# Performance work log

Hardware: AMD Instinct MI355X
Metric: run time of the kernel (lower is better)

## Reference

```python
import math
import jax, jax.numpy as jnp
from jax import lax
import numpy as np

D_MODEL = 1024
BATCH = 4
SEQ = 4096
DEPTH = 2

PLE_DIM = 256
HEAD_DIM = 64
ROPE_THETA = 10000.0
Q_BLOCK = 128
NEG = -1e30
BIG = 1e30
EPS = 1e-6
H_A = 8
W_A = H_A * HEAD_DIM
FORGET_BIAS_MEAN = 4.0
H_B = 8
G_B = 2
W_B = H_B * HEAD_DIM
KV_B = G_B * HEAD_DIM
L_CMP = 32
CMP_STRIDE = 16
CMP_HIDDEN = 256
L_SEL = 64
TOP_N = 16
SEL_Q_BLOCK = 64
WINDOW = 512
H_C = 4
DH_C = HEAD_DIM
W_C = H_C * 2 * DH_C
N_BRANCH = 3
SPLIT_SIZES = (W_A, W_A, W_A, H_A, W_A,
               W_B, KV_B, KV_B, KV_B, KV_B, KV_B, KV_B, 3 * H_B, W_B,
               2 * H_C * DH_C, 2 * H_C * DH_C, W_C, W_C,
               N_BRANCH * D_MODEL)
N_IN = sum(SPLIT_SIZES)


def rmsnorm(x, g):
    xf = x.astype(jnp.float32)
    y = xf * lax.rsqrt(jnp.mean(xf * xf, axis=-1, keepdims=True) + EPS)
    return (y * g.astype(jnp.float32)).astype(x.dtype)


def rope(t, positions):
    half = t.shape[-1] // 2
    inv_freq = ROPE_THETA ** (-jnp.arange(half, dtype=jnp.float32) / half)
    ang = positions.astype(jnp.float32)[:, :, None, None] * inv_freq
    cos, sin = jnp.cos(ang), jnp.sin(ang)
    tf = t.astype(jnp.float32)
    t1, t2 = tf[..., :half], tf[..., half:]
    return jnp.concatenate([t1 * cos - t2 * sin, t2 * cos + t1 * sin], axis=-1).astype(t.dtype)


def split_cols(proj):
    points = np.cumsum(np.array(SPLIT_SIZES))[:-1].tolist()
    return jnp.split(proj, points, axis=-1)


def forgetting_attention(q, k, v, logf):
    B, S, H, Dh = q.shape
    nb = S // Q_BLOCK
    scale = Dh ** -0.5
    c = jnp.cumsum(logf, axis=1)
    c_keys = c.transpose(0, 2, 1)
    q_blocks = q.reshape(B, nb, Q_BLOCK, H, Dh).transpose(1, 0, 2, 3, 4)
    c_blocks = c.reshape(B, nb, Q_BLOCK, H).transpose(1, 0, 3, 2)
    kpos = jnp.arange(S)

    def block(args):
        n, qi, ci = args
        s = jnp.einsum('bqhd,bkhd->bhqk', qi, k, preferred_element_type=jnp.float32) * scale
        s = s + ci[..., None] - c_keys[:, :, None, :]
        qpos = n * Q_BLOCK + jnp.arange(Q_BLOCK)
        mask = kpos[None, :] <= qpos[:, None]
        prob = jax.nn.softmax(jnp.where(mask, s, NEG), axis=-1)
        return jnp.einsum('bhqk,bkhd->bqhd', prob.astype(v.dtype), v)

    out = lax.map(block, (jnp.arange(nb), q_blocks, c_blocks))
    return out.transpose(1, 0, 2, 3, 4).reshape(B, S, H, Dh)


def compress_blocks(t, pe, w1, b1, w2):
    B, S, G, Dh = t.shape
    n_c = (S - L_CMP) // CMP_STRIDE + 1
    idx = jnp.arange(n_c)[:, None] * CMP_STRIDE + jnp.arange(L_CMP)[None, :]
    blocks = t[:, idx] + pe[None, None, :, None, :]
    flat = blocks.transpose(0, 1, 3, 2, 4).reshape(B, n_c, G, L_CMP * Dh)
    hid = jax.nn.silu(flat @ w1 + b1)
    return hid @ w2


def nsa_attention(q, q_rot, k_cmp, v_cmp, k_sel, v_sel, k_win, v_win, gates):
    B, S, H, Dh = q.shape
    G = k_sel.shape[2]
    hpg = H // G
    scale = Dh ** -0.5
    n_c = k_cmp.shape[1]
    n_sel = S // L_SEL
    top_n = min(TOP_N, n_sel)
    t = jnp.arange(S)

    qg = q.reshape(B, S, G, hpg, Dh)
    s_c = jnp.einsum('bsghd,bcgd->bghsc', qg, k_cmp, preferred_element_type=jnp.float32) * scale
    c_end = jnp.arange(n_c) * CMP_STRIDE + L_CMP - 1
    mask_c = c_end[None, :] <= t[:, None]
    p_c = jax.nn.softmax(jnp.where(mask_c, s_c, NEG), axis=-1) * mask_c
    o_cmp = jnp.einsum('bghsc,bcgd->bsghd', p_c.astype(v_cmp.dtype), v_cmp).reshape(B, S, H, Dh)

    c_start = jnp.arange(n_c) * CMP_STRIDE
    j_start = jnp.arange(n_sel) * L_SEL
    cover = ((c_start[:, None] < j_start[None, :] + L_SEL)
             & (c_start[:, None] + L_CMP > j_start[None, :])).astype(jnp.float32)
    imp = jnp.einsum('bghsc,cj->bgsj', p_c, cover)
    jj = jnp.arange(n_sel)[None, :]
    tb = (t // L_SEL)[:, None]
    valid = jj <= tb
    forced = (jj == 0) | (jj == tb) | (jj == tb - 1)
    score = jnp.where(forced, BIG, jnp.where(valid, imp, -BIG))
    _, sel_idx = lax.top_k(score, top_n)

    ks_blk = k_sel.reshape(B, n_sel, L_SEL, G, Dh).transpose(0, 3, 1, 2, 4)
    vs_blk = v_sel.reshape(B, n_sel, L_SEL, G, Dh).transpose(0, 3, 1, 2, 4)
    nqb = S // SEL_Q_BLOCK
    q_sb = q_rot.reshape(B, nqb, SEL_Q_BLOCK, G, hpg, Dh).transpose(1, 0, 3, 2, 4, 5)
    idx_sb = sel_idx.reshape(B, G, nqb, SEL_Q_BLOCK, top_n).transpose(2, 0, 1, 3, 4)
    bi = jnp.arange(B)[:, None, None, None]
    gi = jnp.arange(G)[None, :, None, None]

    def sel_block(args):
        n, qi, ii = args
        kg = ks_blk[bi, gi, ii]
        vg = vs_blk[bi, gi, ii]
        s = jnp.einsum('bgqhd,bgqnld->bghqnl', qi, kg, preferred_element_type=jnp.float32) * scale
        kpos = ii[..., None] * L_SEL + jnp.arange(L_SEL)
        qpos = n * SEL_Q_BLOCK + jnp.arange(SEL_Q_BLOCK)
        mask = kpos <= qpos[None, None, :, None, None]
        s = jnp.where(mask[:, :, None], s, NEG).reshape(B, G, hpg, SEL_Q_BLOCK, top_n * L_SEL)
        prob = jax.nn.softmax(s, axis=-1).reshape(B, G, hpg, SEL_Q_BLOCK, top_n, L_SEL)
        return jnp.einsum('bghqnl,bgqnld->bqghd', prob.astype(vg.dtype), vg)

    o_sel = lax.map(sel_block, (jnp.arange(nqb), q_sb, idx_sb))
    o_sel = o_sel.transpose(1, 0, 2, 3, 4, 5).reshape(B, S, H, Dh)

    kw_pad = jnp.pad(k_win, ((0, 0), (WINDOW, 0), (0, 0), (0, 0)))
    vw_pad = jnp.pad(v_win, ((0, 0), (WINDOW, 0), (0, 0), (0, 0)))
    nwb = S // Q_BLOCK
    q_wb = q_rot.reshape(B, nwb, Q_BLOCK, G, hpg, Dh).transpose(1, 0, 2, 3, 4, 5)
    ii_ = jnp.arange(Q_BLOCK)[:, None]
    jw = jnp.arange(Q_BLOCK + WINDOW)[None, :]
    band = (jw > ii_) & (jw <= ii_ + WINDOW)

    def win_block(args):
        n, qi = args
        kk = lax.dynamic_slice_in_dim(kw_pad, n * Q_BLOCK, Q_BLOCK + WINDOW, axis=1)
        vv = lax.dynamic_slice_in_dim(vw_pad, n * Q_BLOCK, Q_BLOCK + WINDOW, axis=1)
        s = jnp.einsum('bqghd,bkgd->bghqk', qi, kk, preferred_element_type=jnp.float32) * scale
        mask = band & (n * Q_BLOCK + jw - WINDOW >= 0)
        prob = jax.nn.softmax(jnp.where(mask, s, NEG), axis=-1)
        return jnp.einsum('bghqk,bkgd->bqghd', prob.astype(vv.dtype), vv)

    o_win = lax.map(win_block, (jnp.arange(nwb), q_wb))
    o_win = o_win.transpose(1, 0, 2, 3, 4, 5).reshape(B, S, H, Dh)

    return gates[..., 0:1] * o_cmp + gates[..., 1:2] * o_sel + gates[..., 2:3] * o_win


def differential_attention(q, k, v, lam, lam_init, subln_g):
    B, S, H, _, Dh = q.shape
    nb = S // Q_BLOCK
    scale = Dh ** -0.5
    q_blocks = q.reshape(B, nb, Q_BLOCK, H, 2, Dh).transpose(1, 0, 2, 3, 4, 5)
    kpos = jnp.arange(S)

    def block(args):
        n, qi = args
        s = jnp.einsum('bqhmd,bkhmd->bhmqk', qi, k, preferred_element_type=jnp.float32) * scale
        qpos = n * Q_BLOCK + jnp.arange(Q_BLOCK)
        mask = kpos[None, :] <= qpos[:, None]
        prob = jax.nn.softmax(jnp.where(mask, s, NEG), axis=-1)
        w = prob[:, :, 0] - lam * prob[:, :, 1]
        return jnp.einsum('bhqk,bkhe->bqhe', w.astype(v.dtype), v)

    out = lax.map(block, (jnp.arange(nb), q_blocks))
    out = out.transpose(1, 0, 2, 3, 4).reshape(B, S, H, 2 * Dh)
    return rmsnorm(out, subln_g) * (1.0 - lam_init)


def setup_inputs(seed: int = 0) -> dict:
    key = jax.random.key(seed)
    ks = jax.random.split(key, 24)
    f32 = jnp.float32

    def nrm(k, shape, scale):
        return jax.random.normal(k, shape, f32) * scale

    x = nrm(ks[0], (BATCH, SEQ, D_MODEL), 1.0)
    p = nrm(ks[1], (DEPTH, BATCH, SEQ, PLE_DIM), 1.0)
    offset = jax.random.randint(ks[2], (BATCH, 1), 0, 1024, dtype=jnp.int32)
    positions = offset + jnp.arange(SEQ, dtype=jnp.int32)[None, :]
    return {
        'x': x,
        'p': p,
        'positions': positions,
        'norm_g': 1.0 + nrm(ks[3], (DEPTH, D_MODEL), 0.02),
        'w_in': nrm(ks[4], (DEPTH, D_MODEL, N_IN), D_MODEL ** -0.5),
        'b_forget': FORGET_BIAS_MEAN + nrm(ks[5], (DEPTH, H_A), 0.5),
        'cmp_pe_k': nrm(ks[6], (DEPTH, L_CMP, HEAD_DIM), 0.1),
        'cmp_w1_k': nrm(ks[7], (DEPTH, L_CMP * HEAD_DIM, CMP_HIDDEN), (L_CMP * HEAD_DIM) ** -0.5),
        'cmp_b1_k': nrm(ks[8], (DEPTH, CMP_HIDDEN), 0.01),
        'cmp_w2_k': nrm(ks[9], (DEPTH, CMP_HIDDEN, HEAD_DIM), CMP_HIDDEN ** -0.5),
        'cmp_pe_v': nrm(ks[10], (DEPTH, L_CMP, HEAD_DIM), 0.1),
        'cmp_w1_v': nrm(ks[11], (DEPTH, L_CMP * HEAD_DIM, CMP_HIDDEN), (L_CMP * HEAD_DIM) ** -0.5),
        'cmp_b1_v': nrm(ks[12], (DEPTH, CMP_HIDDEN), 0.01),
        'cmp_w2_v': nrm(ks[13], (DEPTH, CMP_HIDDEN, HEAD_DIM), CMP_HIDDEN ** -0.5),
        'diff_lam': nrm(ks[14], (DEPTH, 4, DH_C), 0.1),
        'diff_subln_g': 1.0 + nrm(ks[15], (DEPTH, 2 * DH_C), 0.02),
        'w_br_a': nrm(ks[16], (DEPTH, W_A, D_MODEL), W_A ** -0.5),
        'w_br_b': nrm(ks[17], (DEPTH, W_B, D_MODEL), W_B ** -0.5),
        'w_br_c': nrm(ks[18], (DEPTH, W_C, D_MODEL), W_C ** -0.5),
        'w_out': nrm(ks[19], (DEPTH, D_MODEL, D_MODEL), D_MODEL ** -0.5),
        'w_ple': nrm(ks[20], (DEPTH, PLE_DIM, D_MODEL), PLE_DIM ** -0.5),
        'w_ple_gate': nrm(ks[21], (DEPTH, D_MODEL, D_MODEL), D_MODEL ** -0.5),
        'final_g': 1.0 + nrm(ks[22], (D_MODEL,), 0.02),
    }


def reference(x, p, positions, norm_g, w_in, b_forget, cmp_pe_k, cmp_w1_k, cmp_b1_k, cmp_w2_k,
              cmp_pe_v, cmp_w1_v, cmp_b1_v, cmp_w2_v, diff_lam, diff_subln_g,
              w_br_a, w_br_b, w_br_c, w_out, w_ple, w_ple_gate, final_g):
    B, S, D = x.shape
    for i in range(DEPTH):
        h = rmsnorm(x, norm_g[i])
        proj = jnp.einsum('bsd,dn->bsn', h, w_in[i])
        (qa, ka, va, fa, za,
         qb, kcb, vcb, ksb, vsb, kwb, vwb, gb, zb,
         qc, kc, vc, zc, mg) = split_cols(proj)

        logf = jax.nn.log_sigmoid(fa.astype(jnp.float32) + b_forget[i].astype(jnp.float32))
        ya = forgetting_attention(qa.reshape(B, S, H_A, HEAD_DIM), ka.reshape(B, S, H_A, HEAD_DIM),
                                  va.reshape(B, S, H_A, HEAD_DIM), logf)
        ya = ya.reshape(B, S, W_A) * jax.nn.silu(za)

# ... rest of the reference not shown
```

## Files before the change

kernel.hip:

```cpp
#include <hip/hip_runtime.h>
#include <hip/hip_cooperative_groups.h>
#include <cstdio>
#include <cstdint>

typedef unsigned short bf16;
typedef short bf16x8 __attribute__((ext_vector_type(8)));
typedef float f32x4 __attribute__((ext_vector_type(4)));
typedef float f32x16 __attribute__((ext_vector_type(16)));
typedef unsigned u32x4 __attribute__((ext_vector_type(4)));
typedef unsigned u32x2 __attribute__((ext_vector_type(2)));

constexpr int BATCH = 4, SEQ = 4096, DM = 1024, M = BATCH * SEQ, DEPTH = 2, NIN = 8992, NP = 6144;
constexpr float EPS = 1e-6f;
constexpr float LOG2E = 1.4426950408889634f;
constexpr float C2 = 0.125f * LOG2E;
constexpr size_t MiB = 1u << 20;
constexpr size_t OFF_CTL = 0;
constexpr size_t OFF_WIN = 1 * MiB, OFF_WMG = 13 * MiB, OFF_WBR = 19 * MiB, OFF_CW1 = 22 * MiB, OFF_CW2 = 24 * MiB, OFF_CB1 = 24 * MiB + 128 * 1024;
constexpr size_t OFF_WOUT = 25 * MiB, OFF_WPG = 29 * MiB, OFF_WPL = 33 * MiB;
constexpr size_t OFF_XB = 34 * MiB, OFF_ZA = 66 * MiB, OFF_ZB = 82 * MiB, OFF_ZC = 98 * MiB;
constexpr size_t OFF_COS = 114 * MiB, OFF_SIN = 116 * MiB, OFF_PB = 118 * MiB;
constexpr size_t OFF_LOGF = 134 * MiB, OFF_CF = 134 * MiB + 512 * 1024, OFF_GATES = 135 * MiB, OFF_SSP = 136 * MiB + 512 * 1024;
constexpr size_t OFF_KCMP = 136 * MiB + 768 * 1024, OFF_VCMP = 137 * MiB, OFF_SELM = 137 * MiB + 256 * 1024;
constexpr size_t OFF_QA = 139 * MiB, OFF_KA = 155 * MiB, OFF_VA = 171 * MiB, OFF_QB = 187 * MiB, OFF_QC = 203 * MiB, OFF_KC = 219 * MiB, OFF_VC = 235 * MiB;
// ... 626 lines not shown
    for (int r = 0; r < 16; ++r) { p0[r] = __builtin_amdgcn_exp2f(p0[r]); p1[r] = __builtin_amdgcn_exp2f(p1[r]); ls += p0[r] + p1[r]; }
    st.l += ls;
    bf16x8 pf[4]; pack_p(pf, p0, p1);
    LGKM_WAIT0();
    pv2(st.o[0], st.o[1], vf, pf);
    if constexpr (NDB == 4) { v_issue<2>(vf, vaddr); LGKM_WAIT0(); pv2(st.o[2], st.o[3], vf, pf); }
    return moved;
}
__device__ __forceinline__ void pv_only2(f32x16 (&o)[2], unsigned vaddr, const f32x16& p0, const f32x16& p1) {
    VFr vf; v_issue<0>(vf, vaddr); bf16x8 pf[4]; pack_p(pf, p0, p1); LGKM_WAIT0(); pv2(o[0], o[1], vf, pf);
}

__device__ __forceinline__ void fox_unit(unsigned char* lds, unsigned char* ws, int bh, int qb, int dry = 0) {
    int tid_o = threadIdx.x; asm volatile("" : "+v"(tid_o));
    const int tid = tid_o, lane = tid & 63, wid = __builtin_amdgcn_readfirstlane(tid >> 6), r32 = lane & 31, hi = lane >> 5;
    const unsigned lds0 = (unsigned)(uintptr_t)lds;
    const lds_cptr L = (lds_cptr)lds;
    const int qrow = 256 * qb + 32 * wid + r32, wrow0 = 256 * qb + 32 * wid;
    const int NTl = 4 * (qb + 1);
    const char* Kg = (const char*)(ws + OFF_KA) + (size_t)bh * 524288 + wid * 1024 + lane * 16;
    const char* Vg = (const char*)(ws + OFF_VA) + (size_t)bh * 524288 + wid * 1024 + lane * 16;
    const char* Cg = (const char*)(ws + OFF_CF) + (size_t)bh * 16384 + lane * 4;
    const unsigned kdst = (unsigned)__builtin_amdgcn_readfirstlane(lds0 + A_KRING + wid * 1024), vdst = (unsigned)__builtin_amdgcn_readfirstlane(lds0 + A_VRING + wid * 1024),
                   cdst = (unsigned)__builtin_amdgcn_readfirstlane(lds0 + A_CFRING + wid * 256);
#define FOX_DMA(t, slot) do { glds16(Kg + (size_t)(t) * 8192, kdst + (slot) * A_SLOT); glds16(Vg + (size_t)(t) * 8192, vdst + (slot) * A_SLOT); glds4(Cg + (size_t)(t) * 256, cdst + (slot) * 2048); } while (0)
    asm volatile("s_waitcnt vmcnt(0)" ::: "memory");
    FOX_DMA(0, 0); FOX_DMA(1, 1);
    bf16x8 qf[4];
    { const bf16* Q = (const bf16*)(ws + OFF_QA) + ((size_t)bh * 4096 + qrow) * 64 + 8 * hi;
#pragma unroll
      for (int d0 = 0; d0 < 4; ++d0) qf[d0] = *(const bf16x8*)(Q + 16 * d0); }
    FlashSt<2> st; flash_init3<2>(st);
    const int vb = lane_vbase(lane);
    const unsigned kaddr0 = lds0 + A_KRING + hi * 1024 + r32 * 16, vaddr0 = lds0 + A_VRING + vb;
    asm volatile("" : "+v"(qf[0]), "+v"(qf[1]), "+v"(qf[2]), "+v"(qf[3]));
    asm volatile("s_waitcnt vmcnt(0)" ::: "memory");
    asm volatile("s_barrier" ::: "memory");
    int slot = 0;
    for (int t = 0; t < NTl; ++t) {
        const int s2 = (slot >= 1) ? slot - 1 : 2;
        if (t + 2 < NTl) FOX_DMA(t + 2, s2);
        if (64 * t <= wrow0 + 31 && dry != 4) {
            f32x16 p0, p1;
            { const unsigned ca = lds0 + A_CFRING + slot * 2048 + wid * 256 + 16 * hi; f32x4 c0, c1, c2, c3, c4, c5, c6, c7;
              DSR128(c0, ca, 0); DSR128(c1, ca, 32); DSR128(c2, ca, 64); DSR128(c3, ca, 96); DSR128(c4, ca, 128); DSR128(c5, ca, 160); DSR128(c6, ca, 192); DSR128(c7, ca, 224);
              LGKM_WAIT0();
              p0 = __builtin_shufflevector(__builtin_shufflevector(c0, c1, 0, 1, 2, 3, 4, 5, 6, 7), __builtin_shufflevector(c2, c3, 0, 1, 2, 3, 4, 5, 6, 7), 0, 1, 2, 3, 4, 5, 6, 7, 8, 9, 10, 11, 12, 13, 14, 15);
              p1 = __builtin_shufflevector(__builtin_shufflevector(c4, c5, 0, 1, 2, 3, 4, 5, 6, 7), __builtin_shufflevector(c6, c7, 0, 1, 2, 3, 4, 5, 6, 7), 0, 1, 2, 3, 4, 5, 6, 7, 8, 9, 10, 11, 12, 13, 14, 15);
              p0 = p0 - st.m; p1 = p1 - st.m; }
            qk_tile2(p0, p1, kaddr0 + slot * A_SLOT, qf);
            if (64 * t + 63 > wrow0) {
                const int kb = 64 * t + 4 * hi;
#pragma unroll
                for (int r = 0; r < 16; ++r) { const int kv = kb + (r & 3) + 8 * (r >> 2); if (kv > qrow) p0[r] = -INFINITY; if (kv + 32 > qrow) p1[r] = -INFINITY; }
            }
            if (dry != 3) (void)flash_update3<2>(st, p0, p1, vaddr0 + slot * A_SLOT); else { st.o[0] += p0; st.o[1] += p1; }
        }
        if (dry == 2) { asm volatile("s_waitcnt lgkmcnt(0)\n\ts_barrier" ::: "memory"); } else if (t + 2 < NTl) { A_WAIT_BAR(3); } else { A_WAIT_BAR(0); }
        slot = (slot == 2) ? 0 : slot + 1;
    }
#undef FOX_DMA
    const float lt = st.l + __shfl_xor(st.l, 32), il = 1.f / lt;
    const int b = bh >> 3, h = bh & 7;
    bf16* Y = (bf16*)(ws + OFF_ZA) + (size_t)(b * 4096 + qrow) * 512 + h * 64;
    bf16* Yd = dry ? (bf16*)(ws + OFF_SELM) + (tid * 64) : Y;
#pragma unroll
    for (int db = 0; db < 2; ++db)
#pragma unroll
        for (int rq = 0; rq < 4; ++rq) { bf16* yp = Y + 32 * db + 8 * rq + 4 * hi; bf16* yo = Yd + 32 * db + 8 * rq + 4 * hi; const u32x2 z = *(const u32x2*)yp;
            const float z0 = __uint_as_float(z.x << 16), z1 = __uint_as_float(z.x & 0xffff0000u), z2 = __uint_as_float(z.y << 16), z3 = __uint_as_float(z.y & 0xffff0000u);
            u32x2 o; o.x = pk2(st.o[db][4 * rq] * il * z0, st.o[db][4 * rq + 1] * il * z1); o.y = pk2(st.o[db][4 * rq + 2] * il * z2, st.o[db][4 * rq + 3] * il * z3);
            *(u32x2*)yo = o; }
}

__device__ __forceinline__ void diff_unit(unsigned char* lds, unsigned char* ws, int bhc, int qb, const float* subg, float lam, float lam_init, bool dry = false) {
    int tid_o = threadIdx.x; asm volatile("" : "+v"(tid_o));
    const int tid = tid_o, lane = tid & 63, wid = __builtin_amdgcn_readfirstlane(tid >> 6), r32 = lane & 31, hi = lane >> 5;
    const int map = wid >> 2, wl = wid & 3;
    const unsigned lds0 = (unsigned)(uintptr_t)lds;
    const lds_cptr L = (lds_cptr)lds;
    const int b = bhc >> 2, hc = bhc & 3;
    const int qrow = 128 * qb + 32 * wl + r32, wrow0 = 128 * qb + 32 * wl;
    const int NTl = 2 * (qb + 1);
    const char* Kg = (const char*)(ws + OFF_KC) + (size_t)(b * 8 + hc * 2) * 524288 + wid * 1024 + lane * 16;
    const char* Vg = (const char*)(ws + OFF_VC) + (size_t)bhc * 1048576 + wid * 1024 + lane * 16;
    const unsigned kdst = (unsigned)__builtin_amdgcn_readfirstlane(lds0 + A_KRING + wid * 1024), vdst = (unsigned)__builtin_amdgcn_readfirstlane(lds0 + A_VRING + wid * 1024);
#define DIFF_DMA(t, slot) do { glds16(Kg + (size_t)(t) * 8192, kdst + (slot) * A_SLOT); glds16(Kg + 524288 + (size_t)(t) * 8192, kdst + (slot) * A_SLOT + 8192); \
        glds16(Vg + (size_t)(t) * 16384, vdst + (slot) * A_SLOT); glds16(Vg + (size_t)(t) * 16384 + 8192, vdst + (slot) * A_SLOT + 8192); } while (0)
    asm volatile("s_waitcnt vmcnt(0)" ::: "memory");
    DIFF_DMA(0, 0); DIFF_DMA(1, 1);
    bf16x8 qf[4];
    { const bf16* Q = (const bf16*)(ws + OFF_QC) + ((size_t)(b * 8 + hc * 2 + map) * 4096 + qrow) * 64 + 8 * hi;
#pragma unroll
      for (int d0 = 0; d0 < 4; ++d0) qf[d0] = *(const bf16x8*)(Q + 16 * d0); }
    FlashSt<4> st; flash_init3<4>(st);
    f32x16 negm;
#pragma unroll
    for (int r = 0; r < 16; ++r) negm[r] = 0.f;
    const int vb = lane_vbase(lane);
    const unsigned kaddr0 = lds0 + A_KRING + map * 8192 + hi * 1024 + r32 * 16, vaddr0 = lds0 + A_VRING + vb;
    asm volatile("" : "+v"(qf[0]), "+v"(qf[1]), "+v"(qf[2]), "+v"(qf[3]));
    asm volatile("s_waitcnt vmcnt(0)" ::: "memory");
    asm volatile("s_barrier" ::: "memory");
    int slot = 0;
    for (int t = 0; t < NTl; ++t) {
        const int s2 = (slot >= 1) ? slot - 1 : 2;
        if (t + 2 < NTl) DIFF_DMA(t + 2, s2);
        if (64 * t <= wrow0 + 31) {
            f32x16 p0 = negm, p1 = negm;
            qk_tile2(p0, p1, kaddr0 + slot * A_SLOT, qf);
            if (64 * t + 63 > wrow0) {
                const int kb = 64 * t + 4 * hi;
#pragma unroll
                for (int r = 0; r < 16; ++r) { const int kv = kb + (r & 3) + 8 * (r >> 2); if (kv > qrow) p0[r] = -INFINITY; if (kv + 32 > qrow) p1[r] = -INFINITY; }
            }
            if (flash_update3<4>(st, p0, p1, vaddr0 + slot * A_SLOT)) {
#pragma unroll
                for (int r = 0; r < 16; ++r) negm[r] = -st.m; }
        }
        if (t + 2 < NTl) { A_WAIT_BAR(4); } else { A_WAIT_BAR(0); }
        slot = (slot == 2) ? 0 : slot + 1;
    }
#undef DIFF_DMA
    const float lt = st.l + __shfl_xor(st.l, 32), il = 1.f / lt;
    LAS float* stage = (LAS float*)lds + wl * 4096 + r32;
    if (map == 1) {
#pragma unroll
        for (int db = 0; db < 4; ++db)
#pragma unroll
            for (int r = 0; r < 16; ++r) stage[(32 * db + crow(r, hi)) * 32] = st.o[db][r] * il;
    }
    asm volatile("s_waitcnt lgkmcnt(0)\n\ts_barrier" ::: "memory");
    if (map == 0) {
        float ss = 0.f;
#pragma unroll
        for (int db = 0; db < 4; ++db)
#pragma unroll
            for (int r = 0; r < 16; ++r) { const float v = st.o[db][r] * il - lam * stage[(32 * db + crow(r, hi)) * 32]; st.o[db][r] = v; ss += v * v; }
        ss += __shfl_xor(ss, 32);
        const float rs = rsqrtf(ss * (1.f / 128.f) + EPS) * (1.f - lam_init);
        bf16* Y = (bf16*)(ws + OFF_ZC) + (size_t)(b * 4096 + qrow) * 512 + hc * 128;
        bf16* Yd = dry ? (bf16*)(ws + OFF_SELM) + (tid * 128) : Y;
#pragma unroll
        for (int db = 0; db < 4; ++db)
#pragma unroll
            for (int rq = 0; rq < 4; ++rq) { const int d = 32 * db + 8 * rq + 4 * hi; bf16* yp = Y + d; bf16* yo = Yd + d; const u32x2 z = *(const u32x2*)yp; const f32x4 g = *(const f32x4*)(subg + d);
                const float z0 = __uint_as_float(z.x << 16), z1 = __uint_as_float(z.x & 0xffff0000u), z2 = __uint_as_float(z.y << 16), z3 = __uint_as_float(z.y & 0xffff0000u);
                u32x2 o; o.x = pk2(st.o[db][4 * rq] * rs * g[0] * z0, st.o[db][4 * rq + 1] * rs * g[1] * z1); o.y = pk2(st.o[db][4 * rq + 2] * rs * g[2] * z2, st.o[db][4 * rq + 3] * rs * g[3] * z3);
                *(u32x2*)yo = o; }
    }
    asm volatile("s_waitcnt lgkmcnt(0)\n\ts_barrier" ::: "memory");
}

constexpr int N_IMP = A_MISC, N_SELM = N_IMP + 64 * 65 * 4, N_UMASK = N_SELM + 512, N_SEQC = N_UMASK + 16, N_SEQD = N_SEQC + 80, N_CNT = N_SEQD + 16;
template <int MODE> __device__ __forceinline__ void nsa_ring(FlashSt<2>& st, unsigned char* lds, const char* Kg, const char* Vg, unsigned kdst, unsigned vdst, int n, int seqoff,
                                                             const bf16x8 (&qf)[4], int tb, int qloc, unsigned selLo, unsigned selHi, int r32, int hi, int vb) {
    const lds_cptr L = (lds_cptr)lds;
    const LAS unsigned char* seq = (const LAS unsigned char*)(L + seqoff);
    const unsigned lds0r = (unsigned)(uintptr_t)lds;
#define NSA_DMA(j, slot) do { glds16(Kg + (size_t)(j) * 8192, kdst + (slot) * A_SLOT); glds16(Vg + (size_t)(j) * 8192, vdst + (slot) * A_SLOT); } while (0)
    asm volatile("s_waitcnt vmcnt(0)" ::: "memory");
    { const int j0 = __builtin_amdgcn_readfirstlane((int)seq[0]); NSA_DMA(j0, 0); if (n > 1) { const int j1 = __builtin_amdgcn_readfirstlane((int)seq[1]); NSA_DMA(j1, 1); } }
    A_WAIT_BAR(0);
    int slot = 0;
    f32x16 negm;
#pragma unroll
    for (int r = 0; r < 16; ++r) negm[r] = 0.f;
    for (int i = 0; i < n; ++i) {
        const int s2 = (slot >= 1) ? slot - 1 : 2;
        if (i + 2 < n) { const int j2 = __builtin_amdgcn_readfirstlane((int)seq[i + 2]); NSA_DMA(j2, s2); }
        const int j = __builtin_amdgcn_readfirstlane((int)seq[i]);
        f32x16 p0 = negm, p1 = negm;
        qk_tile2(p0, p1, lds0r + A_KRING + hi * 1024 + r32 * 16 + slot * A_SLOT, qf);
        if (j == tb) {
#pragma unroll
            for (int r = 0; r < 16; ++r) { const int kv = 4 * hi + (r & 3) + 8 * (r >> 2); if (kv > qloc) p0[r] = -INFINITY; if (kv + 32 > qloc) p1[r] = -INFINITY; }
        } else if (MODE == 0) {
            const bool sel = (((j < 32) ? (selLo >> j) : (selHi >> (j - 32))) & 1u) != 0u;
            if (!sel) {
#pragma unroll
                for (int r = 0; r < 16; ++r) { p0[r] = -INFINITY; p1[r] = -INFINITY; } }
        } else if (j == tb - 8) {
#pragma unroll
            for (int r = 0; r < 16; ++r) { const int kv = 4 * hi + (r & 3) + 8 * (r >> 2); if (kv <= qloc) p0[r] = -INFINITY; if (kv + 32 <= qloc) p1[r] = -INFINITY; }
        }
        if (flash_update3<2>(st, p0, p1, lds0r + A_VRING + vb + slot * A_SLOT)) {
#pragma unroll
            for (int r = 0; r < 16; ++r) negm[r] = -st.m; }
        if (i + 2 < n) { A_WAIT_BAR(2); } else { A_WAIT_BAR(0); }
        slot = (slot == 2) ? 0 : slot + 1;
    }
#undef NSA_DMA
}
__device__ __forceinline__ void nsa_unit(unsigned char* lds, unsigned char* ws, int bg, int tb, bool dry = false) {
    int tid_o = threadIdx.x; asm volatile("" : "+v"(tid_o));
    const int tid = tid_o, lane = tid & 63, wid = __builtin_amdgcn_readfirstlane(tid >> 6), r32 = lane & 31, hi = lane >> 5;
    const unsigned lds0 = (unsigned)(uintptr_t)lds;
    const lds_cptr L = (lds_cptr)lds;
    const int b = bg >> 1, g = bg & 1, h = 4 * g + (wid >> 1), qloc = 32 * (wid & 1) + r32, t = 64 * tb + qloc, row = b * 4096 + t;
    const unsigned kdst = (unsigned)__builtin_amdgcn_readfirstlane(lds0 + A_KRING + wid * 1024), vdst = (unsigned)__builtin_amdgcn_readfirstlane(lds0 + A_VRING + wid * 1024);
    const int vb = lane_vbase(lane);
    LAS float* imp = (LAS float*)(L + N_IMP);
    LAS unsigned* selm = (LAS unsigned*)(L + N_SELM);
    LAS unsigned* umask = (LAS unsigned*)(L + N_UMASK);
    const int nvmax = 4 * tb + 3, nct = (nvmax + 63) >> 6;
    for (int i = tid; i < 64 * 65; i += 512) imp[i] = 0.f;
    if (tid < 128) selm[tid] = 0u;
    if (tid < 2) umask[tid] = 0u;
    asm volatile("s_waitcnt vmcnt(0)" ::: "memory");
    { const char* Kc = (const char*)(ws + OFF_KCMP) + (size_t)bg * 32768 + wid * 1024 + lane * 16; const char* Vc = (const char*)(ws + OFF_VCMP) + (size_t)bg * 32768 + wid * 1024 + lane * 16;
      for (int ct = 0; ct < nct; ++ct) { glds16(Kc + ct * 8192, kdst + ct * 8192); glds16(Vc + ct * 8192, vdst + ct * 8192); } }
    bf16x8 qf[4];
    const bf16* Qp = (const bf16*)(ws + OFF_QB) + ((size_t)(b * 8 + h) * 4096 + t) * 64 + 8 * hi;
#pragma unroll
    for (int d0 = 0; d0 < 4; ++d0) qf[d0] = *(const bf16x8*)(Qp + 16 * d0);
    const float* gt = (const float*)(ws + OFF_GATES) + (size_t)row * 24 + (h & 7) * 3;
    float g0 = gt[0], g1 = gt[1], g2 = gt[2];
    asm volatile("" : "+v"(qf[0]), "+v"(qf[1]), "+v"(qf[2]), "+v"(qf[3]), "+v"(g0), "+v"(g1), "+v"(g2));
    A_WAIT_BAR(0);
    const int nv = (t >= 31) ? ((t - 31) >> 4) + 1 : 0;
    f32x16 y[2];
    {
        float m = -1e30f, l = 0.f;
        for (int ct = 0; ct < nct; ++ct) {
            f32x16 p0, p1;
#pragma unroll
            for (int r = 0; r < 16; ++r) { p0[r] = 0.f; p1[r] = 0.f; }
            qk_tile2(p0, p1, lds0 + A_KRING + hi * 1024 + r32 * 16 + ct * 8192, qf);
            const int cb = 64 * ct + 4 * hi;
#pragma unroll
            for (int r = 0; r < 16; ++r) { const int c = cb + (r & 3) + 8 * (r >> 2); if (c >= nv) p0[r] = -INFINITY; if (c + 32 >= nv) p1[r] = -INFINITY; }
            const float rm = rowmax32(p0, p1), mn = fmaxf(m, rm);
            float ls = 0.f;
#pragma unroll
            for (int r = 0; r < 16; ++r) ls += __builtin_amdgcn_exp2f(p0[r] - mn) + __builtin_amdgcn_exp2f(p1[r] - mn);
            l = l * __builtin_amdgcn_exp2f(m - mn) + ls; m = mn;
        }
        const float lt = l + __shfl_xor(l, 32), il = lt > 0.f ? 1.f / lt : 0.f;
        f32x16 oc[2];
#pragma unroll
        for (int r = 0; r < 16; ++r) { oc[0][r] = 0.f; oc[1][r] = 0.f; }
        for (int ct = 0; ct < nct; ++ct) {
            f32x16 p0, p1;
#pragma unroll
            for (int r = 0; r < 16; ++r) { p0[r] = 0.f; p1[r] = 0.f; }
            qk_tile2(p0, p1, lds0 + A_KRING + hi * 1024 + r32 * 16 + ct * 8192, qf);
            const int cb = 64 * ct + 4 * hi;
#pragma unroll
            for (int r = 0; r < 16; ++r) { const int c = cb + (r & 3) + 8 * (r >> 2);
                p0[r] = (c >= nv) ? 0.f : __builtin_amdgcn_exp2f(p0[r] - m) * il; p1[r] = (c + 32 >= nv) ? 0.f : __builtin_amdgcn_exp2f(p1[r] - m) * il; }
            LAS float* ir = imp + qloc * 65 + 16 * ct + hi;
#pragma unroll
            for (int rq = 0; rq < 4; ++rq) {
                const float q0 = (p0[4 * rq] + p0[4 * rq + 1]) + (p0[4 * rq + 2] + p0[4 * rq + 3]), q1 = (p1[4 * rq] + p1[4 * rq + 1]) + (p1[4 * rq + 2] + p1[4 * rq + 3]);
                __hip_atomic_fetch_add(ir + 2 * rq, q0, __ATOMIC_RELAXED, __HIP_MEMORY_SCOPE_WORKGROUP);
                __hip_atomic_fetch_add(ir + 2 * rq + 1, p0[4 * rq + 3], __ATOMIC_RELAXED, __HIP_MEMORY_SCOPE_WORKGROUP);
                __hip_atomic_fetch_add(ir + 8 + 2 * rq, q1, __ATOMIC_RELAXED, __HIP_MEMORY_SCOPE_WORKGROUP);
                if (16 * ct + 8 + 2 * rq + hi + 1 < 64) __hip_atomic_fetch_add(ir + 8 + 2 * rq + 1, p1[4 * rq + 3], __ATOMIC_RELAXED, __HIP_MEMORY_SCOPE_WORKGROUP);
            }
            pv_only2(oc, lds0 + A_VRING + vb + ct * 8192, p0, p1);
        }
#pragma unroll
        for (int r = 0; r < 16; ++r) { y[0][r] = g0 * oc[0][r]; y[1][r] = g0 * oc[1][r]; }
    }
    asm volatile("s_waitcnt lgkmcnt(0)\n\ts_barrier" ::: "memory");
    {
        const int q = tid >> 3, part = tid & 7;
        float sc[8];
#pragma unroll
        for (int i = 0; i < 8; ++i) { const int j = 8 * part + i; const bool forced = (j == 0) || (j == tb) || (j == tb - 1);
            sc[i] = forced ? 1e30f : (j <= tb ? imp[q * 65 + j] : -1e30f); }
#pragma unroll
        for (int i = 0; i < 8; ++i) imp[q * 65 + 8 * part + i] = sc[i];
        asm volatile("s_waitcnt lgkmcnt(0)\n\ts_barrier" ::: "memory");
        int rank[8];
#pragma unroll
        for (int i = 0; i < 8; ++i) rank[i] = 0;
        for (int k = 0; k < 64; ++k) { const float sk = imp[q * 65 + k];
#pragma unroll
            for (int i = 0; i < 8; ++i) rank[i] += (sk > sc[i] || (sk == sc[i] && k < 8 * part + i)) ? 1 : 0; }
        unsigned bits = 0u;
#pragma unroll
        for (int i = 0; i < 8; ++i) bits |= (rank[i] < 16) ? (1u << i) : 0u;
        bits <<= 8 * (part & 3);
        __hip_atomic_fetch_or(selm + q * 2 + (part >> 2), bits, __ATOMIC_RELAXED, __HIP_MEMORY_SCOPE_WORKGROUP);
        __hip_atomic_fetch_or(umask + (part >> 2), bits, __ATOMIC_RELAXED, __HIP_MEMORY_SCOPE_WORKGROUP);
        asm volatile("s_waitcnt lgkmcnt(0)\n\ts_barrier" ::: "memory");
        if (tid == 0) {
            LAS unsigned char* sq = (LAS unsigned char*)(L + N_SEQC); LAS unsigned char* sd = (LAS unsigned char*)(L + N_SEQD); LAS int* cnt = (LAS int*)(L + N_CNT);
            const unsigned long long um = ((unsigned long long)umask[1] << 32) | umask[0];
            int n = 0; sq[n++] = (unsigned char)tb;
            for (int j = 0; j < tb; ++j) if ((um >> j) & 1ull) sq[n++] = (unsigned char)j;
            cnt[0] = n;
            int n2 = 0; sd[n2++] = (unsigned char)tb;
            for (int j = (tb >= 8 ? tb - 8 : 0); j < tb; ++j) sd[n2++] = (unsigned char)j;
            cnt[1] = n2;
        }
        asm volatile("s_waitcnt lgkmcnt(0)\n\ts_barrier" ::: "memory");
    }
    const unsigned selLo = selm[qloc * 2], selHi = selm[qloc * 2 + 1];
    const int nC = __builtin_amdgcn_readfirstlane(((const LAS int*)(L + N_CNT))[0]), nD = __builtin_amdgcn_readfirstlane(((const LAS int*)(L + N_CNT))[1]);
    { const float* cs = (const float*)(ws + OFF_COS) + (size_t)row * 32 + 4 * hi; const float* sn = (const float*)(ws + OFF_SIN) + (size_t)row * 32 + 4 * hi;
#pragma unroll
      for (int d0 = 0; d0 < 4; ++d0) { const f32x4 c = *(const f32x4*)(cs + 8 * d0), s = *(const f32x4*)(sn + 8 * d0); u32x4 w = __builtin_bit_cast(u32x4, qf[d0]); u32x4 o;
#pragma unroll
          for (int e = 0; e < 4; ++e) { const float x1 = __uint_as_float(w[e] << 16), x2 = __uint_as_float(w[e] & 0xffff0000u); o[e] = pk2(x1 * c[e] - x2 * s[e], x2 * c[e] + x1 * s[e]); }
          qf[d0] = __builtin_bit_cast(bf16x8, o); } }
    asm volatile("" : "+v"(qf[0]), "+v"(qf[1]), "+v"(qf[2]), "+v"(qf[3]));
    {
        FlashSt<2> st; flash_init3<2>(st);
        const char* Kg = (const char*)(ws + OFF_KSEL) + (size_t)bg * 524288 + wid * 1024 + lane * 16; const char* Vg = (const char*)(ws + OFF_VSEL) + (size_t)bg * 524288 + wid * 1024 + lane * 16;
        nsa_ring<0>(st, lds, Kg, Vg, kdst, vdst, nC, N_SEQC, qf, tb, qloc, selLo, selHi, r32, hi, vb);
        const float lt = st.l + __shfl_xor(st.l, 32), sc = g1 / lt;
#pragma unroll
        for (int r = 0; r < 16; ++r) { y[0][r] += sc * st.o[0][r]; y[1][r] += sc * st.o[1][r]; }
    }
    {
        FlashSt<2> st; flash_init3<2>(st);
        const char* Kg = (const char*)(ws + OFF_KWIN) + (size_t)bg * 524288 + wid * 1024 + lane * 16; const char* Vg = (const char*)(ws + OFF_VWIN) + (size_t)bg * 524288 + wid * 1024 + lane * 16;
        nsa_ring<1>(st, lds, Kg, Vg, kdst, vdst, nD, N_SEQD, qf, tb, qloc, selLo, selHi, r32, hi, vb);
        const float lt = st.l + __shfl_xor(st.l, 32), sc = g2 / lt;
#pragma unroll
        for (int r = 0; r < 16; ++r) { y[0][r] += sc * st.o[0][r]; y[1][r] += sc * st.o[1][r]; }
    }
    bf16* Y = (bf16*)(ws + OFF_ZB) + (size_t)row * 512 + h * 64;
    bf16* Yd = dry ? (bf16*)(ws + OFF_SELM) + (tid * 64) : Y;
#pragma unroll
    for (int db = 0; db < 2; ++db)
#pragma unroll
        for (int rq = 0; rq < 4; ++rq) { bf16* yp = Y + 32 * db + 8 * rq + 4 * hi; bf16* yo = Yd + 32 * db + 8 * rq + 4 * hi; const u32x2 z = *(const u32x2*)yp;
            const float z0 = __uint_as_float(z.x << 16), z1 = __uint_as_float(z.x & 0xffff0000u), z2 = __uint_as_float(z.y << 16), z3 = __uint_as_float(z.y & 0xffff0000u);
            u32x2 o; o.x = pk2(y[db][4 * rq] * z0, y[db][4 * rq + 1] * z1); o.y = pk2(y[db][4 * rq + 2] * z2, y[db][4 * rq + 3] * z3);
            *(u32x2*)yo = o; }
}

__device__ __forceinline__ void compress_unit(unsigned char* lds, unsigned char* ws, int kv, int bg, int rc) {
    int tid_o = threadIdx.x; asm volatile("" : "+v"(tid_o));
    const int tid = tid_o, lane = tid & 63, wid = __builtin_amdgcn_readfirstlane(tid >> 6), r32 = lane & 31, hi = lane >> 5;
    const unsigned lds0 = (unsigned)(uintptr_t)lds;
    { const char* Ab = (const char*)(ws + (kv ? OFF_VCB : OFF_KCB)) + ((size_t)bg * 4096 + 512 * rc) * 128;
      asm volatile("s_waitcnt vmcnt(0)" ::: "memory");
#pragma unroll
      for (int i = 0; i < 9; ++i) { const int q = (i * 8 + wid) * 64 + lane, blk = q / 129, qq = q - blk * 129; const int sg = blk * 128 + (qq < 128 ? qq : 127);
          glds16(Ab + (size_t)sg * 16, (unsigned)__builtin_amdgcn_readfirstlane(lds0 + (i * 8 + wid) * 1024)); }
      asm volatile("s_waitcnt vmcnt(0)\n\ts_barrier" ::: "memory"); }
    const bf16* Bp = (const bf16*)(ws + OFF_CW1) + (size_t)kv * 256 * 2048 + ((size_t)wid * 128 * 64 + lane) * 8;
    const lds_cptr Al = (lds_cptr)lds + 2064 * r32 + 16 * hi;
    f32x16 acc;
#pragma unroll
    for (int r = 0; r < 16; ++r) acc[r] = 0.f;
#pragma unroll 8
    for (int l = 0; l < 32; ++l) {
        const lds_cptr ap = Al + l * 128 + (l >> 4) * 16;
#pragma unroll
        for (int q = 0; q < 4; ++q) {
            const bf16x8 a = *(const LAS bf16x8*)(ap + q * 32), w = *(const bf16x8*)(Bp + (size_t)(4 * l + q) * 512);
            acc = __builtin_amdgcn_mfma_f32_32x32x16_bf16(w, a, acc, 0, 0, 0);
        }
    }
    const float* cb = (const float*)(ws + OFF_CB1) + kv * 256 + 32 * wid + 4 * hi;
    bf16x8 hf[2];
    { float hv[16];
#pragma unroll
      for (int rq = 0; rq < 4; ++rq) { const f32x4 bb = *(const f32x4*)(cb + 8 * rq);
#pragma unroll
          for (int e = 0; e < 4; ++e) hv[4 * rq + e] = siluf_(acc[4 * rq + e] + bb[e]); }
      u32x4 w0, w1;
      w0.x = pk2(hv[0], hv[1]); w0.y = pk2(hv[2], hv[3]); w0.z = pk2(hv[4], hv[5]); w0.w = pk2(hv[6], hv[7]);
      w1.x = pk2(hv[8], hv[9]); w1.y = pk2(hv[10], hv[11]); w1.z = pk2(hv[12], hv[13]); w1.w = pk2(hv[14], hv[15]);
      hf[0] = __builtin_bit_cast(bf16x8, w0); hf[1] = __builtin_bit_cast(bf16x8, w1); }
    const bf16* W2 = (const bf16*)(ws + OFF_CW2) + (size_t)kv * 64 * 256 + 32 * wid + 4 * hi;
    f32x16 po[2];
#pragma unroll
    for (int dbk = 0; dbk < 2; ++dbk) {
#pragma unroll
        for (int r = 0; r < 16; ++r) po[dbk][r] = 0.f;
#pragma unroll
        for (int s = 0; s < 2; ++s) {
            const bf16* wr = W2 + (size_t)(32 * dbk + r32) * 256 + 16 * s;
            const u32x2 lo = *(const u32x2*)wr, hh = *(const u32x2*)(wr + 8);
            u32x4 wv; wv.x = lo.x; wv.y = lo.y; wv.z = hh.x; wv.w = hh.y;
            po[dbk] = __builtin_amdgcn_mfma_f32_32x32x16_bf16(__builtin_bit_cast(bf16x8, wv), hf[s], po[dbk], 0, 0, 0);
        }
    }
    LAS float* part = (LAS float*)lds;
    __syncthreads();
#pragma unroll
    for (int dbk = 0; dbk < 2; ++dbk)
#pragma unroll
        for (int r = 0; r < 16; ++r) part[(wid * 64 + 32 * dbk + crow(r, hi)) * 32 + r32] = po[dbk][r];
    __syncthreads();
    {
        const int row = tid & 31, d4 = tid >> 5, cc = 32 * rc + row;
        float o[4];
#pragma unroll
        for (int e = 0; e < 4; ++e) { float sum = 0.f;
#pragma unroll
            for (int w = 0; w < 8; ++w) sum += part[(w * 64 + 4 * d4 + e) * 32 + row];
            o[e] = (cc < 255) ? sum : 0.f; }
        bf16* dst = (bf16*)(ws + (kv ? OFF_VCMP : OFF_KCMP)) + (size_t)bg * 16384 + (kv ? vtile_off(cc, 4 * d4) : ktile_off(cc, 4 * d4));
        store_bf<4>(dst, o);
    }
    __syncthreads();
}
__device__ __forceinline__ void cumsum_unit(unsigned char* lds, unsigned char* ws, int bh) {
    int tid_o = threadIdx.x; asm volatile("" : "+v"(tid_o));
    const int tid = tid_o, lane = tid & 63, wid = tid >> 6, b = bh >> 3, h = bh & 7;
    const float* lf = (const float*)(ws + OFF_LOGF) + ((size_t)(b * 4096 + 8 * tid)) * 8 + h;
    float v[8]; float s = 0.f;
#pragma unroll
    for (int i = 0; i < 8; ++i) { s += lf[i * 8]; v[i] = s; }
    float incl = s;
#pragma unroll
    for (int of = 1; of < 64; of <<= 1) { const float t = __shfl_up(incl, of); if (lane >= of) incl += t; }
    LAS float* wsum = (LAS float*)lds;
    __syncthreads();
    if (lane == 63) wsum[wid] = incl;
    __syncthreads();
    float base = incl - s;
    for (int w = 0; w < wid; ++w) base += wsum[w];
    float* cf = (float*)(ws + OFF_CF) + (size_t)bh * 4096 + 8 * tid;
    f32x4 o0 = {-(base + v[0]), -(base + v[1]), -(base + v[2]), -(base + v[3])}, o1 = {-(base + v[4]), -(base + v[5]), -(base + v[6]), -(base + v[7])};
    *(f32x4*)cf = o0; *(f32x4*)(cf + 4) = o1;
    __syncthreads();
}

constexpr size_t OFF_BAR = OFF_CTL + 131072;
constexpr int LDS_BARST = 131072 + 64;
#define XB_TMO      128
#define XB_XCNT(j)  (256  + 64 * (j))
#define XB_XSUB(j)  (1280 + 64 * (j))
#define XB_XGEN(j)  (2304 + 64 * (j))
#define XB_TOP      3328
#define XB_TOPGEN   3392
#define XCD_BAR_WORDS 3456
#define XB_SPIN_CAP (1u << 18)

__device__ __forceinline__ unsigned xb_ld(unsigned* p)              { return __hip_atomic_load(p, __ATOMIC_RELAXED, __HIP_MEMORY_SCOPE_AGENT); }
__device__ __forceinline__ unsigned xb_add(unsigned* p, unsigned v) { return __hip_atomic_fetch_add(p, v, __ATOMIC_RELAXED, __HIP_MEMORY_SCOPE_AGENT); }
// ... 311 lines not shown
```

Baseline: 2.341 ms.

## Replace LDS atomics in NSA top-k importance with per-head partial buffers and ballot

The NSA importance accumulation no longer uses workgroup-scope LDS float atomics. Each head pair now writes its own XOR-swizzled partial buffer, with cross-half carries done by lane shuffles, and the four partials are summed when the scores are read. The top-k ranking loop is limited to valid blocks (k <= tb) and split into ranges so the tie-break compare only runs where it is needed. Selection masks are written as bytes, with the union built by a wave ballot instead of atomic ORs, which also removes the zero-initialisation pass. The risk is that the hardcoded LDS offsets could overlap other regions such as the K/V rings.

```diff
diff --git a/kernel.hip b/kernel.hip
--- a/kernel.hip
+++ b/kernel.hip
@@ -802,7 +802,7 @@
     asm volatile("s_waitcnt lgkmcnt(0)\n\ts_barrier" ::: "memory");
 }
 
-constexpr int N_IMP = A_MISC, N_SELM = N_IMP + 64 * 65 * 4, N_UMASK = N_SELM + 512, N_SEQC = N_UMASK + 16, N_SEQD = N_SEQC + 80, N_CNT = N_SEQD + 16;
+constexpr int N_SELM = 131072 + 256, N_UMASK = N_SELM + 512, N_SEQC = N_UMASK + 16, N_SEQD = N_SEQC + 80, N_CNT = N_SEQD + 16;
 template <int MODE> __device__ __forceinline__ void nsa_ring(FlashSt<2>& st, unsigned char* lds, const char* Kg, const char* Vg, unsigned kdst, unsigned vdst, int n, int seqoff,
                                                              const bf16x8 (&qf)[4], int tb, int qloc, unsigned selLo, unsigned selHi, int r32, int hi, int vb) {
     const lds_cptr L = (lds_cptr)lds;
@@ -850,13 +850,11 @@
     const int b = bg >> 1, g = bg & 1, h = 4 * g + (wid >> 1), qloc = 32 * (wid & 1) + r32, t = 64 * tb + qloc, row = b * 4096 + t;
     const unsigned kdst = (unsigned)__builtin_amdgcn_readfirstlane(lds0 + A_KRING + wid * 1024), vdst = (unsigned)__builtin_amdgcn_readfirstlane(lds0 + A_VRING + wid * 1024);
     const int vb = lane_vbase(lane);
-    LAS float* imp = (LAS float*)(L + N_IMP);
+    LAS float* imp0 = (LAS float*)(L + 32768);
+    LAS float* imp1 = (LAS float*)(L + 81920);
     LAS unsigned* selm = (LAS unsigned*)(L + N_SELM);
     LAS unsigned* umask = (LAS unsigned*)(L + N_UMASK);
     const int nvmax = 4 * tb + 3, nct = (nvmax + 63) >> 6;
-    for (int i = tid; i < 64 * 65; i += 512) imp[i] = 0.f;
-    if (tid < 128) selm[tid] = 0u;
-    if (tid < 2) umask[tid] = 0u;
     asm volatile("s_waitcnt vmcnt(0)" ::: "memory");
     { const char* Kc = (const char*)(ws + OFF_KCMP) + (size_t)bg * 32768 + wid * 1024 + lane * 16; const char* Vc = (const char*)(ws + OFF_VCMP) + (size_t)bg * 32768 + wid * 1024 + lane * 16;
       for (int ct = 0; ct < nct; ++ct) { glds16(Kc + ct * 8192, kdst + ct * 8192); glds16(Vc + ct * 8192, vdst + ct * 8192); } }
@@ -890,6 +888,9 @@
         f32x16 oc[2];
 #pragma unroll
         for (int r = 0; r < 16; ++r) { oc[0][r] = 0.f; oc[1][r] = 0.f; }
+        float carry = 0.f;
+        LAS float* ih = ((wid >> 1) == 0 ? imp0 : imp1 + ((wid >> 1) - 1) * 4096) + qloc * 64;
+        const int isw = qloc ^ (hi << 5);
         for (int ct = 0; ct < nct; ++ct) {
             f32x16 p0, p1;
 #pragma unroll
@@ -899,14 +900,14 @@
 #pragma unroll
             for (int r = 0; r < 16; ++r) { const int c = cb + (r & 3) + 8 * (r >> 2);
                 p0[r] = (c >= nv) ? 0.f : __builtin_amdgcn_exp2f(p0[r] - m) * il; p1[r] = (c + 32 >= nv) ? 0.f : __builtin_amdgcn_exp2f(p1[r] - m) * il; }
-            LAS float* ir = imp + qloc * 65 + 16 * ct + hi;
-#pragma unroll
-            for (int rq = 0; rq < 4; ++rq) {
-                const float q0 = (p0[4 * rq] + p0[4 * rq + 1]) + (p0[4 * rq + 2] + p0[4 * rq + 3]), q1 = (p1[4 * rq] + p1[4 * rq + 1]) + (p1[4 * rq + 2] + p1[4 * rq + 3]);
-                __hip_atomic_fetch_add(ir + 2 * rq, q0, __ATOMIC_RELAXED, __HIP_MEMORY_SCOPE_WORKGROUP);
-                __hip_atomic_fetch_add(ir + 2 * rq + 1, p0[4 * rq + 3], __ATOMIC_RELAXED, __HIP_MEMORY_SCOPE_WORKGROUP);
-                __hip_atomic_fetch_add(ir + 8 + 2 * rq, q1, __ATOMIC_RELAXED, __HIP_MEMORY_SCOPE_WORKGROUP);
-                if (16 * ct + 8 + 2 * rq + hi + 1 < 64) __hip_atomic_fetch_add(ir + 8 + 2 * rq + 1, p1[4 * rq + 3], __ATOMIC_RELAXED, __HIP_MEMORY_SCOPE_WORKGROUP);
+            {
+                float qs[8], px[8];
+#pragma unroll
+                for (int k = 0; k < 4; ++k) { qs[k] = (p0[4 * k] + p0[4 * k + 1]) + (p0[4 * k + 2] + p0[4 * k + 3]); qs[4 + k] = (p1[4 * k] + p1[4 * k + 1]) + (p1[4 * k + 2] + p1[4 * k + 3]);
+                    px[k] = __shfl_xor(p0[4 * k + 3], 32); px[4 + k] = __shfl_xor(p1[4 * k + 3], 32); }
+#pragma unroll
+                for (int k = 0; k < 8; ++k) { const float prev = k ? px[k - 1] : carry; ih[(16 * ct + 2 * k + hi) ^ isw] = qs[k] + (hi ? px[k] : prev); }
+                carry = px[7];
             }
             pv_only2(oc, lds0 + A_VRING + vb + ct * 8192, p0, p1);
         }
@@ -915,26 +916,37 @@
     }
     asm volatile("s_waitcnt lgkmcnt(0)\n\ts_barrier" ::: "memory");
     {
-        const int q = tid >> 3, part = tid & 7;
+        const int q = lane, part = wid, j0 = 8 * part;
+        LAS float* s0 = imp0 + q * 64;
         float sc[8];
 #pragma unroll
-        for (int i = 0; i < 8; ++i) { const int j = 8 * part + i; const bool forced = (j == 0) || (j == tb) || (j == tb - 1);
-            sc[i] = forced ? 1e30f : (j <= tb ? imp[q * 65 + j] : -1e30f); }
-#pragma unroll
-        for (int i = 0; i < 8; ++i) imp[q * 65 + 8 * part + i] = sc[i];
+        for (int i = 0; i < 8; ++i) { const int j = j0 + i; const bool forced = (j == 0) || (j == tb) || (j == tb - 1);
+            const int c = (j ^ ((j & 1) << 5)) ^ q;
+            const float sm = (s0[c] + imp1[q * 64 + c]) + (imp1[4096 + q * 64 + c] + imp1[8192 + q * 64 + c]);
+            sc[i] = forced ? 1e30f : (j <= tb ? sm : -1e30f); }
+#pragma unroll
+        for (int i = 0; i < 8; ++i) { const int j = j0 + i; s0[(j ^ ((j & 1) << 5)) ^ q] = sc[i]; }
         asm volatile("s_waitcnt lgkmcnt(0)\n\ts_barrier" ::: "memory");
         int rank[8];
 #pragma unroll
         for (int i = 0; i < 8; ++i) rank[i] = 0;
-        for (int k = 0; k < 64; ++k) { const float sk = imp[q * 65 + k];
-#pragma unroll
-            for (int i = 0; i < 8; ++i) rank[i] += (sk > sc[i] || (sk == sc[i] && k < 8 * part + i)) ? 1 : 0; }
-        unsigned bits = 0u;
-#pragma unroll
-        for (int i = 0; i < 8; ++i) bits |= (rank[i] < 16) ? (1u << i) : 0u;
-        bits <<= 8 * (part & 3);
-        __hip_atomic_fetch_or(selm + q * 2 + (part >> 2), bits, __ATOMIC_RELAXED, __HIP_MEMORY_SCOPE_WORKGROUP);
-        __hip_atomic_fetch_or(umask + (part >> 2), bits, __ATOMIC_RELAXED, __HIP_MEMORY_SCOPE_WORKGROUP);
+        const int kend = tb + 1, e1 = j0 < kend ? j0 : kend, e2 = j0 + 8 < kend ? j0 + 8 : kend;
+#pragma unroll 4
+        for (int k = 0; k < e1; ++k) { const float sk = s0[(k ^ ((k & 1) << 5)) ^ q];
+#pragma unroll
+            for (int i = 0; i < 8; ++i) rank[i] += (sk >= sc[i]) ? 1 : 0; }
+        for (int k = e1; k < e2; ++k) { const float sk = s0[(k ^ ((k & 1) << 5)) ^ q];
+#pragma unroll
+            for (int i = 0; i < 8; ++i) rank[i] += (sk > sc[i] || (sk == sc[i] && k < j0 + i)) ? 1 : 0; }
+#pragma unroll 4
+        for (int k = e2; k < kend; ++k) { const float sk = s0[(k ^ ((k & 1) << 5)) ^ q];
+#pragma unroll
+            for (int i = 0; i < 8; ++i) rank[i] += (sk > sc[i]) ? 1 : 0; }
+        unsigned bits = 0u, ub = 0u;
+#pragma unroll
+        for (int i = 0; i < 8; ++i) { const bool in = rank[i] < 16; bits |= in ? (1u << i) : 0u; ub |= (__builtin_amdgcn_ballot_w64(in) != 0ull) ? (1u << i) : 0u; }
+        ((LAS unsigned char*)selm)[q * 8 + part] = (unsigned char)bits;
+        if (lane == 0) ((LAS unsigned char*)umask)[part] = (unsigned char)ub;
         asm volatile("s_waitcnt lgkmcnt(0)\n\ts_barrier" ::: "memory");
         if (tid == 0) {
             LAS unsigned char* sq = (LAS unsigned char*)(L + N_SEQC); LAS unsigned char* sd = (LAS unsigned char*)(L + N_SEQD); LAS int* cnt = (LAS int*)(L + N_CNT);
```

Result: faster. 2.238 ms (-4.4%).
